# Kernel optimization log

Hardware: AMD Instinct MI355X
Metric: run time of the kernel (lower is better)

Reference implementation:

```python
import math
import jax, jax.numpy as jnp
from jax import lax
import numpy as np


D_MODEL = 1024
BATCH = 32
SEQ = 2048
DEPTH = 2
DEC_BATCH = 8
DEC_SEQ = 32
PAST_LEN = 1024

CHUNK = 64
Q_BLOCK = 128
DA_HEADS = 4
DA_HD = 64
DA_QK = 2 * DA_HD
DA_VD = 2 * DA_HD
DA_WIDTH = DA_HEADS * DA_VD
M_HEADS = 4
M_HD = 128
M_WIDTH = M_HEADS * M_HD
CONV_W = 4
D_FF = -(-8 * D_MODEL // (3 * 256)) * 256
IN_SIZES = (DA_HEADS * DA_QK, DA_HEADS * DA_QK, DA_WIDTH, 2 * M_WIDTH, M_WIDTH, 2 * M_HEADS, M_WIDTH)
IN_COLS = int(sum(IN_SIZES))
IN_SPLITS = tuple(int(v) for v in np.cumsum(IN_SIZES)[:-1])
ALPHA = (2 * DEPTH) ** 0.25
BETA = (8 * DEPTH) ** -0.25
LN_EPS = 1e-5
F32 = jnp.float32


def layer_norm(x, g=None, b=None):
    xf = x.astype(F32)
    mu = xf.mean(-1, keepdims=True)
    var = jnp.mean(jnp.square(xf - mu), -1, keepdims=True)
    y = (xf - mu) * lax.rsqrt(var + LN_EPS)
    if g is not None:
        y = y * g.astype(F32) + b.astype(F32)
    return y.astype(x.dtype)


def head_norm(h, g, center):
    hf = h.astype(F32)
    if center:
        hf = hf - hf.mean(-1, keepdims=True)
    y = hf * lax.rsqrt(jnp.mean(hf * hf, -1, keepdims=True) + LN_EPS)
    return y.reshape(*h.shape[:-2], -1) * g.astype(F32)


def alibi_slopes(n):
    return jnp.asarray([2.0 ** (-8.0 * (i + 1) / n) for i in range(n)], F32)


def diff_attention(q, k, v, q_pos, k_pos, lam):
    s = jnp.einsum('bqhcd,bkhcd->bhcqk', q.astype(F32), k.astype(F32)) * (DA_HD ** -0.5)
    dist = jnp.abs(q_pos[:, None] - k_pos[None, :]).astype(F32)
    bias = -alibi_slopes(DA_HEADS)[:, None, None, None] * dist
    visible = (k_pos[None, :] // CHUNK) <= (q_pos[:, None] // CHUNK)
    s = jnp.where(visible, s + bias, -jnp.inf)
    p = jax.nn.softmax(s, axis=-1)
    w = p[:, :, 0] - lam * p[:, :, 1]
    return jnp.einsum('bhqk,bkhd->bqhd', w, v.astype(F32))


def diff_attention_prompt(q, k, v, lam):
    B, S = q.shape[0], q.shape[1]
    nblk = S // Q_BLOCK
    k_pos = jnp.arange(S)
    qb = q.reshape(B, nblk, Q_BLOCK, *q.shape[2:]).swapaxes(0, 1)

    def one_block(args):
        q_blk, i = args
        q_pos = i * Q_BLOCK + jnp.arange(Q_BLOCK)
        return diff_attention(q_blk, k, v, q_pos, k_pos, lam)

    out = lax.map(one_block, (qb, jnp.arange(nblk)))
    return out.swapaxes(0, 1).reshape(B, S, DA_HEADS, DA_VD)


def mlstm_chunk(state, inp):
    C, n, m = state
    q, k, v, ig, lf = inp
    L = q.shape[1]
    b = jnp.cumsum(lf, axis=1)
    Dm = b[:, :, None, :] - b[:, None, :, :] + ig[:, None, :, :]
    causal = jnp.tril(jnp.ones((L, L), dtype=bool))
    Dm = jnp.where(causal[None, :, :, None], Dm, -jnp.inf)
    inter = b + m[:, None, :]
    m_t = jnp.maximum(inter, Dm.max(axis=2))
    w_intra = jnp.exp(Dm - m_t[:, :, None, :])
    w_inter = jnp.exp(inter - m_t)
    qk = jnp.einsum('bthd,bshd->btsh', q, k) * w_intra
    num = jnp.einsum('btsh,bshd->bthd', qk, v) + w_inter[..., None] * jnp.einsum('bhvd,bthd->bthv', C, q)
    den = qk.sum(axis=2) + w_inter * jnp.einsum('bhd,bthd->bth', n, q)
    h = num / jnp.maximum(jnp.abs(den), jnp.exp(-m_t))[..., None]
    bL = b[:, -1]
    dec_s = bL[:, None, :] - b + ig
    m_new = jnp.maximum(bL + m, dec_s.max(axis=1))
    ws = jnp.exp(dec_s - m_new[:, None, :])
    wc = jnp.exp(bL + m - m_new)
    C_new = wc[..., None, None] * C + jnp.einsum('bsh,bshv,bshd->bhvd', ws, v, k)
    n_new = wc[..., None] * n + jnp.einsum('bsh,bshd->bhd', ws, k)
    return (C_new, n_new, m_new), h


def mlstm_prompt(q, k, v, ig, lf):
    B, S = q.shape[0], q.shape[1]
    nc = S // CHUNK

    def chunks(a):
        return a.reshape(B, nc, CHUNK, *a.shape[2:]).swapaxes(0, 1)

    init = (jnp.zeros((B, M_HEADS, M_HD, M_HD), F32), jnp.zeros((B, M_HEADS, M_HD), F32),
            jnp.zeros((B, M_HEADS), F32))
    state, h = lax.scan(mlstm_chunk, init, (chunks(q), chunks(k), chunks(v), chunks(ig), chunks(lf)))
    return h.swapaxes(0, 1).reshape(B, S, M_HEADS, M_HD), state


def causal_conv(u, buf, w, b):
    T = u.shape[1]
    full = jnp.concatenate([buf.astype(u.dtype), u], axis=1)
    y = b
    for j in range(CONV_W):
        y = y + full[:, j:j + T] * w[j]
    return jax.nn.silu(y), full[:, -(CONV_W - 1):]


def trunk_layer(x, c, layer, attend, recur, conv_buf,
                w_ada, b_ada, w_in, b_if, conv_w, conv_b, lam_p, da_norm_w, m_norm_w,
                w_br_a, w_br_b, w_gate, b_gate, w_o, ln1_g, ln1_b, w_gu, w_down, ln2_g, ln2_b):
    B, T, _ = x.shape
    mod = jnp.einsum('bd,de->be', jax.nn.silu(c), w_ada) + b_ada
    sh1, sc1, g1, sh2, sc2, g2 = jnp.split(mod[:, None, :], 6, axis=-1)
    h = layer_norm(x) * (1 + sc1) + sh1
    z = jnp.einsum('btd,de->bte', h, w_in)
    a_q, a_k, a_v, m_qk, m_v, m_if, m_o = jnp.split(z, IN_SPLITS, axis=-1)
    aq = a_q.reshape(B, T, DA_HEADS, 2, DA_HD)
    ak = a_k.reshape(B, T, DA_HEADS, 2, DA_HD)
    av = a_v.reshape(B, T, DA_HEADS, DA_VD)
    lam_init = 0.8 - 0.6 * math.exp(-0.3 * layer)
    lp = lam_p.astype(F32)
    lam = jnp.exp(jnp.sum(lp[0] * lp[1])) - jnp.exp(jnp.sum(lp[2] * lp[3])) + lam_init
    a_out = attend(aq, ak, av, lam)
    qk_c, conv_state = causal_conv(m_qk, conv_buf, conv_w, conv_b)
    mq, mk = jnp.split(qk_c, 2, axis=-1)
    mq = mq.reshape(B, T, M_HEADS, M_HD).astype(F32)
    mk = mk.reshape(B, T, M_HEADS, M_HD).astype(F32) * (M_HD ** -0.5)
    mv = m_v.reshape(B, T, M_HEADS, M_HD).astype(F32)
    gates = (m_if + b_if).astype(F32)
    ig = gates[..., :M_HEADS]
    lf = jax.nn.log_sigmoid(gates[..., M_HEADS:])
    m_out, m_state = recur(mq, mk, mv, ig, lf)
    a_n = head_norm(a_out, da_norm_w, False) * (1.0 - lam_init)
    m_n = head_norm(m_out, m_norm_w, True) * jax.nn.sigmoid(m_o.astype(F32))
    y_a = a_n.astype(x.dtype) @ w_br_a
    y_b = m_n.astype(x.dtype) @ w_br_b
    g_a, g_b = jnp.split(jax.nn.sigmoid(h @ w_gate + b_gate), 2, axis=-1)
    mix = (g_a * y_a + g_b * y_b) @ w_o
    x = layer_norm(ALPHA * x + (1 + g1) * mix, ln1_g, ln1_b)
    h2 = layer_norm(x) * (1 + sc2) + sh2
    gt, up = jnp.split(h2 @ w_gu, 2, axis=-1)
    ffn = (jax.nn.silu(gt) * up) @ w_down
    x = layer_norm(ALPHA * x + (1 + g2) * ffn, ln2_g, ln2_b)
    k_rows = ak.reshape(B, T, DA_HEADS, DA_QK)
    return x.astype(c.dtype), k_rows, av, m_state, conv_state


def setup_inputs(seed: int = 0) -> dict:
    key = jax.random.key(seed)
    ks = iter(jax.random.split(key, 48))

    def nrm(shape, s):
        return jax.random.normal(next(ks), shape, F32) * s

    col_scale = np.ones((IN_COLS,), np.float32)
    off = np.cumsum((0,) + IN_SIZES)
    col_scale[off[2]:off[3]] = BETA
    col_scale[off[4]:off[5]] = BETA
    b_if = jnp.concatenate([nrm((DEPTH, M_HEADS), 0.1),
                            jnp.broadcast_to(jnp.linspace(3.0, 6.0, M_HEADS), (DEPTH, M_HEADS)) + nrm((DEPTH, M_HEADS), 0.1)], -1)
    return {
        'x_prompt': nrm((BATCH, SEQ, D_MODEL), 1.0),
        'x_sample': nrm((DEC_BATCH, DEC_SEQ, D_MODEL), 1.0),
        'c_prompt': nrm((BATCH, D_MODEL), 1.0),
        'c_sample': nrm((DEC_BATCH, D_MODEL), 1.0),
        'cache_attn_k': nrm((DEPTH, DEC_BATCH, PAST_LEN, DA_HEADS, DA_QK), 1.0),
        'cache_attn_v': nrm((DEPTH, DEC_BATCH, PAST_LEN, DA_HEADS, DA_VD), 0.5),
        'state_mlstm_C': nrm((DEPTH, DEC_BATCH, M_HEADS, M_HD, M_HD), 0.3),
        'state_mlstm_n': nrm((DEPTH, DEC_BATCH, M_HEADS, M_HD), 0.3),
        'state_mlstm_m': nrm((DEPTH, DEC_BATCH, M_HEADS), 1.0),
        'state_mlstm_conv': nrm((DEPTH, DEC_BATCH, CONV_W - 1, 2 * M_WIDTH), 1.0),
        'w_ada': nrm((DEPTH, D_MODEL, 6 * D_MODEL), 0.2 * D_MODEL ** -0.5),
        'b_ada': nrm((DEPTH, 6 * D_MODEL), 0.01),
        'w_in': nrm((DEPTH, D_MODEL, IN_COLS), D_MODEL ** -0.5) * jnp.asarray(col_scale),
        'b_if': b_if,
        'conv_w': nrm((DEPTH, CONV_W, 2 * M_WIDTH), CONV_W ** -0.5),
        'conv_b': nrm((DEPTH, 2 * M_WIDTH), 0.01),
        'lam_p': nrm((DEPTH, 4, DA_HD), 0.1),
        'da_norm_w': 1.0 + nrm((DEPTH, DA_WIDTH), 0.02),
        'm_norm_w': 1.0 + nrm((DEPTH, M_WIDTH), 0.02),
        'w_br_a': nrm((DEPTH, DA_WIDTH, D_MODEL), BETA * DA_WIDTH ** -0.5),
        'w_br_b': nrm((DEPTH, M_WIDTH, D_MODEL), BETA * M_WIDTH ** -0.5),
        'w_gate': nrm((DEPTH, D_MODEL, 2 * D_MODEL), D_MODEL ** -0.5),
        'b_gate': nrm((DEPTH, 2 * D_MODEL), 0.01),
        'w_o': nrm((DEPTH, D_MODEL, D_MODEL), BETA * D_MODEL ** -0.5),
        'ln1_g': 1.0 + nrm((DEPTH, D_MODEL), 0.02),
        'ln1_b': nrm((DEPTH, D_MODEL), 0.01),
        'w_gu': nrm((DEPTH, D_MODEL, 2 * D_FF), D_MODEL ** -0.5),
        'w_down': nrm((DEPTH, D_FF, D_MODEL), BETA * D_FF ** -0.5),
        'ln2_g': 1.0 + nrm((DEPTH, D_MODEL), 0.02),
        'ln2_b': nrm((DEPTH, D_MODEL), 0.01),
    }


def reference(x_prompt, x_sample, c_prompt, c_sample, cache_attn_k, cache_attn_v,
              state_mlstm_C, state_mlstm_n, state_mlstm_m, state_mlstm_conv,
              w_ada, b_ada, w_in, b_if, conv_w, conv_b, lam_p, da_norm_w, m_norm_w,
              w_br_a, w_br_b, w_gate, b_gate, w_o, ln1_g, ln1_b, w_gu, w_down, ln2_g, ln2_b):
    xp, xs = x_prompt, x_sample
    Bp = xp.shape[0]
    Bs, Ts = xs.shape[0], xs.shape[1]
    P = cache_attn_k.shape[2]
    kp_l, vp_l, Cp_l, np_l, mp_l, cvp_l = [], [], [], [], [], []
    ks_l, vs_l, Cs_l, ns_l, ms_l, cvs_l = [], [], [], [], [], []
    for l in range(DEPTH):
        weights = (w_ada[l], b_ada[l], w_in[l], b_if[l], conv_w[l], conv_b[l], lam_p[l], da_norm_w[l],
                   m_norm_w[l], w_br_a[l], w_br_b[l], w_gate[l], b_gate[l], w_o[l], ln1_g[l], ln1_b[l],
                   w_gu[l], w_down[l], ln2_g[l], ln2_b[l])
        conv0 = jnp.zeros((Bp, CONV_W - 1, 2 * M_WIDTH), xp.dtype)
        xp, k_new, v_new, (C_f, n_f, m_f), cv = trunk_layer(
            xp, c_prompt, l, diff_attention_prompt, mlstm_prompt, conv0, *weights)
        kp_l.append(k_new); vp_l.append(v_new); Cp_l.append(C_f); np_l.append(n_f); mp_l.append(m_f); cvp_l.append(cv)

        ck = cache_attn_k[l].reshape(Bs, P, DA_HEADS, 2, DA_HD)
        cvv = cache_attn_v[l]

        def attend_sample(q, k, v, lam, ck=ck, cvv=cvv):
            k_all = jnp.concatenate([ck.astype(k.dtype), k], axis=1)
            v_all = jnp.concatenate([cvv.astype(v.dtype), v], axis=1)
# ... rest of the reference not shown
```

## Files before the change

### kernel.hip

```cpp
#include <hip/hip_runtime.h>
#include <hip/hip_cooperative_groups.h>
#include <cstdio>
namespace cg = cooperative_groups;

#define DI __device__ __forceinline__
typedef unsigned short u16;
using bf16x8 = __attribute__((ext_vector_type(8))) short;
using f32x16 = __attribute__((ext_vector_type(16))) float;
#define MFMA(a, b, c) __builtin_amdgcn_mfma_f32_32x32x16_bf16((a), (b), (c), 0, 0, 0)

constexpr int TOKP = 65536, TOKS = 256, TOK = 65792;
constexpr int NTHR = 512;
constexpr float LN_EPS = 1e-5f;
constexpr float ALPHA = 1.41421356237f;
constexpr float LOG2E = 1.44269504089f;

constexpr size_t WS_WT_IN   = 0;
constexpr size_t WS_WT_GATE = WS_WT_IN + 2ull * 3584 * 1024 * 2;
constexpr size_t WS_WT_BRA  = WS_WT_GATE + 2ull * 2048 * 1024 * 2;
constexpr size_t WS_WT_BRB  = WS_WT_BRA + 2ull * 1024 * 512 * 2;
constexpr size_t WS_WT_O    = WS_WT_BRB + 2ull * 1024 * 512 * 2;
constexpr size_t WS_WT_GU   = WS_WT_O + 2ull * 1024 * 1024 * 2;
constexpr size_t WS_WT_DOWN = WS_WT_GU + 2ull * 5632 * 1024 * 2;
constexpr size_t WS_MOD     = WS_WT_DOWN + 2ull * 1024 * 2816 * 2;
// ... 72 lines not shown
constexpr int GS_STRIDE = 144;
constexpr int GS_STAGE = 512 * GS_STRIDE;
constexpr int GS_BASE = 64;

DI void gemm_mainloop(f32x16 (&acc)[4][2], const u16* __restrict__ A, int lda, const u16* __restrict__ Wt, int ldw, int K,
                      int m0, int n0, unsigned char* smem) {
  const int tid = otid(), lane = tid & 63, w = tid >> 6;
  const int wm = w >> 2, wn = w & 3, r = lane & 31, h = lane >> 5;
  const int lrow = tid >> 3, lcc = tid & 7;
  const u16* ap = A + (size_t)(m0 + lrow) * lda + lcc * 8;
  const int bn = n0 + 2 * (lrow & 31) + ((lrow >> 5) & 1);
  const u16* bp = Wt + (size_t)bn * ldw + lcc * 8;
  const size_t astep = (size_t)64 * lda, bstep = (size_t)64 * ldw;
  unsigned char* sbase = smem + GS_BASE;
  const int woff = lrow * GS_STRIDE + lcc * 16;
  const int nk = K >> 6;
  uint4 s0, s1, s2, s3, s4, s5, s6, s7, u0, u1, u2, u3, u4, u5, u6, u7;
  int kn = 1;
#define G_ADV() do { const int adv = (kn < nk) ? 64 : 0; ap += adv; bp += adv; ++kn; } while (0)
#define G_ISSUE_A() do { s0 = *(const uint4*)(ap); s1 = *(const uint4*)(ap + astep); s2 = *(const uint4*)(ap + 2 * astep); s3 = *(const uint4*)(ap + 3 * astep); \
    s4 = *(const uint4*)(bp); s5 = *(const uint4*)(bp + bstep); s6 = *(const uint4*)(bp + 2 * bstep); s7 = *(const uint4*)(bp + 3 * bstep); } while (0)
#define G_ISSUE_B() do { u0 = *(const uint4*)(ap); u1 = *(const uint4*)(ap + astep); u2 = *(const uint4*)(ap + 2 * astep); u3 = *(const uint4*)(ap + 3 * astep); \
    u4 = *(const uint4*)(bp); u5 = *(const uint4*)(bp + bstep); u6 = *(const uint4*)(bp + 2 * bstep); u7 = *(const uint4*)(bp + 3 * bstep); } while (0)
#define G_WRITE_A(sn) do { *(uint4*)((sn) + woff) = s0; *(uint4*)((sn) + woff + 64 * GS_STRIDE) = s1; *(uint4*)((sn) + woff + 128 * GS_STRIDE) = s2; \
    *(uint4*)((sn) + woff + 192 * GS_STRIDE) = s3; *(uint4*)((sn) + woff + 256 * GS_STRIDE) = s4; *(uint4*)((sn) + woff + 320 * GS_STRIDE) = s5; \
    *(uint4*)((sn) + woff + 384 * GS_STRIDE) = s6; *(uint4*)((sn) + woff + 448 * GS_STRIDE) = s7; } while (0)
#define G_WRITE_B(sn) do { *(uint4*)((sn) + woff) = u0; *(uint4*)((sn) + woff + 64 * GS_STRIDE) = u1; *(uint4*)((sn) + woff + 128 * GS_STRIDE) = u2; \
    *(uint4*)((sn) + woff + 192 * GS_STRIDE) = u3; *(uint4*)((sn) + woff + 256 * GS_STRIDE) = u4; *(uint4*)((sn) + woff + 320 * GS_STRIDE) = u5; \
    *(uint4*)((sn) + woff + 384 * GS_STRIDE) = u6; *(uint4*)((sn) + woff + 448 * GS_STRIDE) = u7; } while (0)
  const int aoff = (wm * 128 + r) * GS_STRIDE + h * 16;
  const int boff = (256 + wn * 64 + r) * GS_STRIDE + h * 16;
#define G_COMPUTE(st) do { _Pragma("unroll") for (int ks = 0; ks < 4; ++ks) {                                              \
      bf16x8 fa[4], fb[2];                                                                                               \
      _Pragma("unroll") for (int mi = 0; mi < 4; ++mi) fa[mi] = *(const bf16x8*)((st) + aoff + mi * 32 * GS_STRIDE + ks * 32); \
      fb[0] = *(const bf16x8*)((st) + boff + ks * 32);                                                                   \
      fb[1] = *(const bf16x8*)((st) + boff + 32 * GS_STRIDE + ks * 32);                                                  \
      _Pragma("unroll") for (int mi = 0; mi < 4; ++mi) {                                                                 \
        acc[mi][0] = MFMA(fa[mi], fb[0], acc[mi][0]);                                                                    \
        acc[mi][1] = MFMA(fa[mi], fb[1], acc[mi][1]);                                                                    \
      }                                                                                                                  \
      __builtin_amdgcn_sched_barrier(0);                                                                                 \
    } } while (0)
  G_ISSUE_A();
  G_WRITE_A(sbase);
  G_ADV(); G_ISSUE_A();
  G_ADV(); G_ISSUE_B();
  __syncthreads();
  for (int kt = 0; kt < nk; kt += 2) {
    G_WRITE_A(sbase + GS_STAGE);
    G_ADV(); G_ISSUE_A();
    __builtin_amdgcn_sched_barrier(0);
    G_COMPUTE(sbase);
    __syncthreads();
    G_WRITE_B(sbase);
    G_ADV(); G_ISSUE_B();
    __builtin_amdgcn_sched_barrier(0);
    G_COMPUTE(sbase + GS_STAGE);
    __syncthreads();
  }
#undef G_ADV
#undef G_ISSUE_A
#undef G_ISSUE_B
#undef G_WRITE_A
#undef G_WRITE_B
#undef G_COMPUTE
}

DI int rot_unused_(int) { return 0; }
DI bool tile_of(int i, int MT, int NT, int& mt, int& nt) {
  const int per = gridDim.x >> 3;
  const int L = i * (int)gridDim.x + (int)(blockIdx.x & 7) * per + (int)(blockIdx.x >> 3);
  if (L >= MT * NT) return false;
  const int nig = 8 * NT, gid = L / nig, fm = gid * 8, gsz = min(MT - fm, 8), rem = L - gid * nig;
  mt = fm + rem % gsz; nt = rem / gsz;
  return true;
}


template <class PF, class EF>
DI void gemm_stream(int lda, int ldw, int K, unsigned char* smem, PF ptrs, EF epi) {
  const int tid = otid(), lane = tid & 63, w = tid >> 6;
  const int wm = w >> 2, wn = w & 3, r = lane & 31, h = lane >> 5;
  unsigned char* sbase = smem + GS_BASE;
  constexpr int HS = 80, SLOT = 512 * HS;
  const int lrow4 = tid >> 2, lc4 = tid & 3;
  const int woff = lrow4 * HS + lc4 * 16;
  const int nh = K >> 5;
  const int brow4 = ((lrow4 >> 6) * 64) + 2 * (lrow4 & 31) + ((lrow4 >> 5) & 1);
  const unsigned oa0 = (unsigned)(lrow4 * lda + lc4 * 8) * 2u, oa1 = oa0 + (unsigned)(128 * lda) * 2u;
  const unsigned ob0 = (unsigned)(brow4 * ldw + lc4 * 8) * 2u, ob1 = ob0 + (unsigned)(128 * ldw) * 2u;
  const int aoff = (wm * 128 + r) * HS + h * 16;
  const int boff = (256 + wn * 64 + r) * HS + h * 16;
#define RAWBAR() do { asm volatile("s_waitcnt lgkmcnt(0)" ::: "memory"); __builtin_amdgcn_s_barrier(); asm volatile("" ::: "memory"); } while (0)
#define BAR0() do { asm volatile("" ::: "memory"); __builtin_amdgcn_s_barrier(); asm volatile("" ::: "memory"); } while (0)
  for (int it = 0;; ++it) {
    const char *ap, *bp;
    {
      const u16 *ta, *tb;
      if (!ptrs(it, ta, tb)) break;
      ap = (const char*)ta; bp = (const char*)tb;
    }
    f32x16 acc[4][2];
#pragma unroll
    for (int a = 0; a < 4; ++a)
#pragma unroll
      for (int b = 0; b < 2; ++b) zero16(acc[a][b]);
    uint4 s0, s1, s2, s3, u0, u1, u2, u3;
    int kn = 0;
#define H_ADV() do { const int adv = (kn + 1 < nh) ? 64 : 0; ap += adv; bp += adv; ++kn; } while (0)
#define H_ISSUE_A() do { s0 = *(const uint4*)(ap + oa0); s1 = *(const uint4*)(ap + oa1); s2 = *(const uint4*)(bp + ob0); s3 = *(const uint4*)(bp + ob1); } while (0)
#define H_ISSUE_B() do { u0 = *(const uint4*)(ap + oa0); u1 = *(const uint4*)(ap + oa1); u2 = *(const uint4*)(bp + ob0); u3 = *(const uint4*)(bp + ob1); } while (0)
#define H_WRITE_A(sl) do { *(uint4*)((sl) + woff) = s0; *(uint4*)((sl) + woff + 128 * HS) = s1; *(uint4*)((sl) + woff + 256 * HS) = s2; *(uint4*)((sl) + woff + 384 * HS) = s3; } while (0)
#define H_WRITE_B(sl) do { *(uint4*)((sl) + woff) = u0; *(uint4*)((sl) + woff + 128 * HS) = u1; *(uint4*)((sl) + woff + 256 * HS) = u2; *(uint4*)((sl) + woff + 384 * HS) = u3; } while (0)
#define H_READ(sl) do { _Pragma("unroll") for (int ks = 0; ks < 2; ++ks) {                                        \
      _Pragma("unroll") for (int mi = 0; mi < 4; ++mi) fa[ks][mi] = *(const bf16x8*)((sl) + aoff + mi * 32 * HS + ks * 32); \
      fb[ks][0] = *(const bf16x8*)((sl) + boff + ks * 32);                                                        \
      fb[ks][1] = *(const bf16x8*)((sl) + boff + 32 * HS + ks * 32); } } while (0)
#define H_MMA() do { _Pragma("unroll") for (int ks = 0; ks < 2; ++ks) { _Pragma("unroll") for (int mi = 0; mi < 4; ++mi) {  \
      acc[mi][0] = MFMA(fa[ks][mi], fb[ks][0], acc[mi][0]);                                                       \
      acc[mi][1] = MFMA(fa[ks][mi], fb[ks][1], acc[mi][1]); } } } while (0)
    H_ISSUE_A(); H_ADV(); H_ISSUE_B();
    H_WRITE_A(sbase);
    H_WRITE_B(sbase + SLOT);
    H_ADV(); H_ISSUE_A(); H_ADV(); H_ISSUE_B();
    __syncthreads();
    if (wm == 1) BAR0();
    int rs = 0, ws = 2;
#pragma unroll 1
    for (int hh = 0; hh < nh; hh += 2) {
      bf16x8 fa[2][4], fb[2][2];
      H_READ(sbase + rs * SLOT);
      H_WRITE_A(sbase + ws * SLOT);
      H_ADV(); H_ISSUE_A();
      __builtin_amdgcn_sched_barrier(0);
      RAWBAR();
      __builtin_amdgcn_sched_barrier(0);
      H_MMA();
      __builtin_amdgcn_sched_barrier(0);
      BAR0();
      rs = (rs == 2) ? 0 : rs + 1; ws = (ws == 2) ? 0 : ws + 1;
      H_READ(sbase + rs * SLOT);
      H_WRITE_B(sbase + ws * SLOT);
      H_ADV(); H_ISSUE_B();
      __builtin_amdgcn_sched_barrier(0);
      RAWBAR();
      __builtin_amdgcn_sched_barrier(0);
      H_MMA();
      __builtin_amdgcn_sched_barrier(0);
      BAR0();
      rs = (rs == 2) ? 0 : rs + 1; ws = (ws == 2) ? 0 : ws + 1;
    }
    if (wm == 0) BAR0();
    epi(it, acc);
#undef H_ADV
#undef H_ISSUE_A
#undef H_ISSUE_B
#undef H_WRITE_A
#undef H_WRITE_B
#undef H_READ
#undef H_MMA
  }
#undef RAWBAR
#undef BAR0
}

DI int map_row(int maptype, int s) {
  if (maptype == 1) return s < 3072 ? s : (s < 3080 ? -1 : s - 8);
  if (maptype == 2) return s < 2816 ? 2 * s : 2 * (s - 2816) + 1;
  return s;
}
DI void transpose_task(const float* __restrict__ src, int Nsrc, u16* __restrict__ dst, int dld, int maptype, int kt, int nt,
                       unsigned char* smem) {
  float* tile = (float*)(smem + 64);
  const int tid = otid();
  const int k0 = kt * 64, s0 = nt * 64;
#pragma unroll
  for (int i = 0; i < 2; ++i) {
    const int kr = (tid >> 4) + 32 * i, nc = (tid & 15) * 4;
    float4 v = make_float4(0.f, 0.f, 0.f, 0.f);
    if (s0 + nc < Nsrc) v = *(const float4*)(src + (size_t)(k0 + kr) * Nsrc + s0 + nc);
    tile[kr * 65 + nc + 0] = v.x; tile[kr * 65 + nc + 1] = v.y; tile[kr * 65 + nc + 2] = v.z; tile[kr * 65 + nc + 3] = v.w;
  }
  __syncthreads();
  {
    const int n = tid >> 3, kc = (tid & 7) * 8;
    const int s = s0 + n;
    const int dr = (s < Nsrc) ? map_row(maptype, s) : -1;
    if (dr >= 0) {
      uint4 o;
      o.x = pack2(tile[(kc + 0) * 65 + n], tile[(kc + 1) * 65 + n]);
      o.y = pack2(tile[(kc + 2) * 65 + n], tile[(kc + 3) * 65 + n]);
      o.z = pack2(tile[(kc + 4) * 65 + n], tile[(kc + 5) * 65 + n]);
      o.w = pack2(tile[(kc + 6) * 65 + n], tile[(kc + 7) * 65 + n]);
      *(uint4*)(dst + (size_t)dr * dld + k0 + kc) = o;
    }
  }
  __syncthreads();
}

DI void adaln_task(const Params& p, int task, unsigned char* smem) {
  const int bhalf = task & 1, cg_ = (task >> 1) % 96, l = (task >> 1) / 96;
  float* cs = (float*)(smem + 64);
  float* red = (float*)(smem + 64 + 20 * 1024 * 4);
  const int tid = otid();
  const float* cp = p.in[2]; const float* csm = p.in[3];
  for (int idx = tid; idx < 20 * 1024; idx += NTHR) {
    const int bb = idx >> 10, d = idx & 1023, b = bhalf * 20 + bb;
    const float c = b < 32 ? cp[b * 1024 + d] : csm[(b - 32) * 1024 + d];
    cs[idx] = siluf_(c);
  }
  __syncthreads();
  const int dseg = tid >> 6, e = cg_ * 64 + (tid & 63);
  const float* wp = p.in[10] + ((size_t)l * 1024 + dseg * 128) * 6144 + e;
  float acc[20];
#pragma unroll
  for (int i = 0; i < 20; ++i) acc[i] = 0.f;
  for (int d = 0; d < 128; ++d) {
    const float wv = wp[(size_t)d * 6144];
    const float* c0 = cs + dseg * 128 + d;
#pragma unroll
    for (int i = 0; i < 20; ++i) acc[i] += c0[i * 1024] * wv;
  }
#pragma unroll
  for (int i = 0; i < 20; ++i) red[(dseg * 20 + i) * 64 + (tid & 63)] = acc[i];
  __syncthreads();
  float* mod = (float*)(p.ws + WS_MOD);
  for (int idx = tid; idx < 20 * 64; idx += NTHR) {
    const int bb = idx >> 6, ec = idx & 63;
    float s = 0.f;
#pragma unroll
    for (int q = 0; q < 8; ++q) s += red[(q * 20 + bb) * 64 + ec];
    const int ee = cg_ * 64 + ec;
    mod[((size_t)l * 40 + bhalf * 20 + bb) * 6144 + ee] = s + p.in[11][l * 6144 + ee];
  }
  __syncthreads();
}

DI void prologue(const Params& p, unsigned char* smem) {
  const int WT_TASKS_L = 912 + 512 + 128 + 128 + 256 + 1408 + 704;
  const int N_WT = 2 * WT_TASKS_L;
  const int N_ADA = 384, N_CK = 512, N_CV = 2048;
  const int total = N_WT + N_ADA + N_CK + N_CV;
  for (int task = blockIdx.x; task < total; task += gridDim.x) {
    if (task < N_WT) {
      const int l = task / WT_TASKS_L; int t = task % WT_TASKS_L;
      if (t < 912) { transpose_task(p.in[12] + (size_t)l * 1024 * 3592, 3592, (u16*)(p.ws + WS_WT_IN) + (size_t)l * 3584 * 1024, 1024, 1, t / 57, t % 57, smem); continue; }
// ... 89 lines not shown
        for (int e = 0; e < 4; ++e) v[i * 4 + e] = v[i * 4 + e] * rstd * lg[i * 4 + e] + lb[i * 4 + e];
        *(float4*)(xr + i * 256 + lane * 4) = make_float4(v[i * 4 + 0], v[i * 4 + 1], v[i * 4 + 2], v[i * 4 + 3]);
      }
    }
    if (second) {
      float s = 0.f;
#pragma unroll
      for (int i = 0; i < 16; ++i) s += v[i];
      const float mean = wave_sum(s, lane) * (1.f / 1024.f);
      float q = 0.f;
#pragma unroll
      for (int i = 0; i < 16; ++i) { v[i] -= mean; q += v[i] * v[i]; }
      const float rstd = rsqrtf(wave_sum(q, lane) * (1.f / 1024.f) + LN_EPS);
#pragma unroll
      for (int i = 0; i < 4; ++i) {
#pragma unroll
        for (int e = 0; e < 4; ++e) v[i * 4 + e] = v[i * 4 + e] * rstd * msc[i * 4 + e] + msh[i * 4 + e];
        uint2 o; o.x = pack2(v[i * 4 + 0], v[i * 4 + 1]); o.y = pack2(v[i * 4 + 2], v[i * 4 + 3]);
        *(uint2*)(H + (size_t)row * 1024 + i * 256 + lane * 4) = o;
      }
      if (gates) {
        float g8[8];
#pragma unroll
        for (int j = 0; j < 8; ++j) {
          float s2 = 0.f;
#pragma unroll
          for (int i = 0; i < 4; ++i) {
            const float4 wv = *(const float4*)(wl + j * 1024 + i * 256 + lane * 4);
            s2 += v[i * 4] * wv.x + v[i * 4 + 1] * wv.y + v[i * 4 + 2] * wv.z + v[i * 4 + 3] * wv.w;
          }
          g8[j] = wave_sum(s2, lane) + bif[j];
        }
        if (lane == 0) {
          *(float4*)(gout + (size_t)row * 8) = make_float4(g8[0], g8[1], g8[2], g8[3]);
          *(float4*)(gout + (size_t)row * 8 + 4) = make_float4(g8[4], g8[5], g8[6], g8[7]);
        }
      }
    }
  };
  auto load_mod = [&](int row, float (&msh)[16], float (&msc)[16]) {
    const float* mb = mod + ((size_t)lm * 40 + batch_of_row(row)) * 6144;
#pragma unroll
    for (int i = 0; i < 4; ++i) {
      const float4 sh = *(const float4*)(mb + shi * 1024 + i * 256 + lane * 4);
      const float4 sc = *(const float4*)(mb + (shi + 1) * 1024 + i * 256 + lane * 4);
      msh[i * 4] = sh.x; msh[i * 4 + 1] = sh.y; msh[i * 4 + 2] = sh.z; msh[i * 4 + 3] = sh.w;
      msc[i * 4] = 1.f + sc.x; msc[i * 4 + 1] = 1.f + sc.y; msc[i * 4 + 2] = 1.f + sc.z; msc[i * 4 + 3] = 1.f + sc.w;
    }
  };
  for (int chunk = blockIdx.x * 8 + w; chunk < TOKP / 32; chunk += gridDim.x * 8) {
    const int row0 = chunk * 32;
    float msh[16], msc[16];
    if (second) load_mod(row0, msh, msc);
    const float* src0 = (mode == 0) ? p.in[0] + (size_t)row0 * 1024 : p.out + (size_t)row0 * 1024;
    float4 nx0 = *(const float4*)(src0 + lane * 4), nx1 = *(const float4*)(src0 + 256 + lane * 4);
    float4 nx2 = *(const float4*)(src0 + 512 + lane * 4), nx3 = *(const float4*)(src0 + 768 + lane * 4);
    for (int ri = 0; ri < 32; ++ri) {
      float v[16];
      v[0] = nx0.x; v[1] = nx0.y; v[2] = nx0.z; v[3] = nx0.w; v[4] = nx1.x; v[5] = nx1.y; v[6] = nx1.z; v[7] = nx1.w;
      v[8] = nx2.x; v[9] = nx2.y; v[10] = nx2.z; v[11] = nx2.w; v[12] = nx3.x; v[13] = nx3.y; v[14] = nx3.z; v[15] = nx3.w;
      {
        const float* sn = src0 + (size_t)(ri < 31 ? ri + 1 : 31) * 1024;
        nx0 = *(const float4*)(sn + lane * 4); nx1 = *(const float4*)(sn + 256 + lane * 4);
        nx2 = *(const float4*)(sn + 512 + lane * 4); nx3 = *(const float4*)(sn + 768 + lane * 4);
      }
      __builtin_amdgcn_sched_barrier(0);
      process(row0 + ri, v, msh, msc);
    }
  }
  if (w == 0) {
    for (int row = TOKP + blockIdx.x; row < TOK; row += gridDim.x) {
      float msh[16], msc[16];
      if (second) load_mod(row, msh, msc);
      const float* src = (mode == 0) ? p.in[1] + (size_t)(row - TOKP) * 1024 : p.out + (size_t)row * 1024;
      float v[16];
#pragma unroll
      for (int i = 0; i < 4; ++i) {
        const float4 t = *(const float4*)(src + i * 256 + lane * 4);
        v[i * 4 + 0] = t.x; v[i * 4 + 1] = t.y; v[i * 4 + 2] = t.z; v[i * 4 + 3] = t.w;
      }
      process(row, v, msh, msc);
    }
  }
}

constexpr int EP_LD = 264;
constexpr int EP_LDT = 68;
DI void zero_acc(f32x16 (&acc)[4][2]) {
#pragma unroll
  for (int a = 0; a < 4; ++a)
#pragma unroll
    for (int b = 0; b < 2; ++b) zero16(acc[a][b]);
}
DI void stage_rm(const f32x16& a0, const f32x16& a1, float* stg, int wm, int wn, int r, int h) {
#pragma unroll
  for (int i = 0; i < 16; ++i) *(float2*)(stg + (wm * 32 + crow(i, h)) * EP_LD + wn * 64 + 2 * r) = make_float2(a0[i], a1[i]);
}
DI void stage_tr(const f32x16& a0, const f32x16& a1, float* stg, int wm, int wn, int r, int h) {
#pragma unroll
  for (int g = 0; g < 4; ++g) {
    *(float4*)(stg + (wn * 64 + 2 * r) * EP_LDT + wm * 32 + 8 * g + 4 * h) = make_float4(a0[4 * g], a0[4 * g + 1], a0[4 * g + 2], a0[4 * g + 3]);
    *(float4*)(stg + (wn * 64 + 2 * r + 1) * EP_LDT + wm * 32 + 8 * g + 4 * h) = make_float4(a1[4 * g], a1[4 * g + 1], a1[4 * g + 2], a1[4 * g + 3]);
  }
}
DI int grow_of(int m0, int mi, int lr) { return m0 + (lr >> 5) * 128 + mi * 32 + (lr & 31); }
DI uint4 pack8f(const float4& a, const float4& b) {
  uint4 o; o.x = pack2(a.x, a.y); o.y = pack2(a.z, a.w); o.z = pack2(b.x, b.y); o.w = pack2(b.z, b.w); return o;
}

DI void write_tr(const Params& p, int l, int m0, int mi, const float* stg, int tid, int which, int chbase) {
  const bool prompt = m0 < TOKP;
#pragma unroll 1
  for (int q = 0; q < 4; ++q) {
    const int cid = q * NTHR + tid, ch = cid >> 3, tc = cid & 7;
    const float4 v0 = *(const float4*)(stg + ch * EP_LDT + tc * 8);
    const float4 v1 = *(const float4*)(stg + ch * EP_LDT + tc * 8 + 4);
    const int row0 = grow_of(m0, mi, tc * 8);
    const int chg = chbase + ch;
    u16* d;
    if (prompt) {
      const int b = row0 >> 11, t = row0 & 2047;
      if (which == 0) d = (u16*)(p.ws + WS_VTP) + ((size_t)b * 512 + chg) * 2048 + t;
      else if (which == 1) d = (u16*)(p.ws + WS_MQKT_P) + ((size_t)b * 1024 + chg) * 2048 + t;
      else d = (u16*)(p.ws + WS_MVT_P) + ((size_t)b * 512 + chg) * 2048 + t;
    } else {
      const int rs = row0 - TOKP, bs = rs >> 5, t = rs & 31;
      if (which == 0) d = (u16*)(p.ws + WS_VTS) + ((size_t)(l * 8 + bs) * 512 + chg) * 1056 + 1024 + t;
      else if (which == 1) d = (u16*)(p.ws + WS_MQKT_S) + ((size_t)bs * 1024 + chg) * 32 + t;
      else d = (u16*)(p.ws + WS_MVT_S) + ((size_t)bs * 512 + chg) * 32 + t;
    }
    *(uint4*)d = pack8f(v0, v1);
  }
}

DI void epi_in(const Params& p, int l, int m0, int n0, f32x16 (&acc)[4][2], unsigned char* smem) {
  const int tid = otid(), lane = tid & 63, w = tid >> 6;
  const int wm = w >> 2, wn = w & 3, r = lane & 31, h = lane >> 5;
  const bool prompt = m0 < TOKP;
  float* stg = (float*)(smem + GS_BASE + GS_STAGE);
  const int seg = n0 < 512 ? 0 : (n0 < 1024 ? 1 : (n0 < 1536 ? 2 : (n0 < 2560 ? 3 : (n0 < 3072 ? 4 : 5))));
  if (seg == 3) {
    const int ch = n0 - 1536 + wn * 64 + 2 * r;
#pragma unroll
    for (int mi = 0; mi < 4; ++mi) {
      const int rb = m0 + wm * 128 + mi * 32 + 4 * h;
#pragma unroll
      for (int i = 0; i < 16; ++i) {
        const int row = rb + (i & 3) + 8 * (i >> 2);
        if (prompt) {
          const int tt = row & 2047;
          if (tt >= 2045) *(float2*)(p.out + O_CVP + ((size_t)(l * 32 + (row >> 11)) * 3 + (tt - 2045)) * 1024 + ch) = make_float2(acc[mi][0][i], acc[mi][1][i]);
        } else {
          const int rs = row - TOKP, tt = rs & 31;
          if (tt >= 29) *(float2*)(p.out + O_CVS + ((size_t)(l * 8 + (rs >> 5)) * 3 + (tt - 29)) * 1024 + ch) = make_float2(acc[mi][0][i], acc[mi][1][i]);
        }
      }
    }
  }
#pragma unroll
  for (int mi = 0; mi < 4; ++mi) {
    if (seg == 0 || seg == 1 || seg == 2 || seg == 5) {
      __syncthreads();
      stage_rm(acc[mi][0], acc[mi][1], stg, wm, wn, r, h);
      __syncthreads();
#pragma unroll 1
      for (int q = 0; q < 4; ++q) {
// ... 10 lines not shown
          *(uint4*)((u16*)(p.ws + WS_MO) + (size_t)row * 512 + (n - 3072)) = pack8f(s0, s1);
        } else {
          const bool isk = seg == 1;
          const int nn = n - (isk ? 512 : 1024);
          float* of = p.out + (isk ? (prompt ? O_KP : O_KSM) : (prompt ? O_VP : O_VSM));
          const size_t orow = prompt ? ((size_t)l * TOKP + row) : ((size_t)l * TOKS + (row - TOKP));
          *(float4*)(of + orow * 512 + nn) = v0;
          *(float4*)(of + orow * 512 + nn + 4) = v1;
          if (isk) {
            u16* kd;
            if (prompt) kd = (u16*)(p.ws + WS_KB) + (size_t)row * 512 + nn;
            else { const int rs = row - TOKP; kd = (u16*)(p.ws + WS_KS) + ((size_t)(l * 8 + (rs >> 5)) * 1056 + 1024 + (rs & 31)) * 512 + nn; }
            *(uint4*)kd = pack8f(v0, v1);
          }
        }
      }
    }
    if (seg == 2 || seg == 3 || seg == 4) {
      __syncthreads();
      stage_tr(acc[mi][0], acc[mi][1], stg, wm, wn, r, h);
      __syncthreads();
      write_tr(p, l, m0, mi, stg, tid, seg == 2 ? 0 : (seg == 3 ? 1 : 2), n0 - (seg == 2 ? 1024 : (seg == 3 ? 1536 : 2560)));
    }
  }
  __syncthreads();
}

DI void phase_in_gate(const Params& p, int l, unsigned char* smem) {
  const int tid = otid(), lane = tid & 63, w = tid >> 6;
  const int wm = w >> 2, wn = w & 3, r = lane & 31, h = lane >> 5;
  const u16* H = (const u16*)(p.ws + WS_H);
  const u16* Win = (const u16*)(p.ws + WS_WT_IN) + (size_t)l * 3584 * 1024;
  const u16* Wg = (const u16*)(p.ws + WS_WT_GATE) + (size_t)l * 2048 * 1024;
  float* stg = (float*)(smem + GS_BASE + GS_STAGE);
  const int NT = 14 + 8, MT = 257;
  auto ptrs = [&](int it, const u16*& ap, const u16*& bp) -> bool {
    int mt, nt;
    if (!tile_of(it, MT, NT, mt, nt)) return false;
    ap = H + (size_t)(mt * 256) * 1024;
    bp = (nt < 14 ? Win + (size_t)(nt * 256) * 1024 : Wg + (size_t)((nt - 14) * 256) * 1024);
    return true;
  };
  auto epi = [&](int it, f32x16 (&acc)[4][2]) {
    const int tid = otid(), lane = tid & 63, w = tid >> 6;
    const int wm = w >> 2, wn = w & 3, r = lane & 31, h = lane >> 5;
    int mt, nt;
    tile_of(it, MT, NT, mt, nt);
    const int m0 = mt * 256;
    if (nt < 14) {
      epi_in(p, l, m0, nt * 256, acc, smem);
    } else {
      const int n0 = (nt - 14) * 256;
      u16* G = (u16*)(p.ws + WS_G);
#pragma unroll
      for (int mi = 0; mi < 4; ++mi) {
        __syncthreads();
        stage_rm(acc[mi][0], acc[mi][1], stg, wm, wn, r, h);
        __syncthreads();
#pragma unroll 1
        for (int q = 0; q < 4; ++q) {
          const int cid = q * NTHR + tid, lr = cid >> 5, c8 = (cid & 31) * 8;
          float4 v0 = *(const float4*)(stg + lr * EP_LD + c8);
          float4 v1 = *(const float4*)(stg + lr * EP_LD + c8 + 4);
          const int row = grow_of(m0, mi, lr), n = n0 + c8;
          const float4 b0 = *(const float4*)(p.in[22] + l * 2048 + n);
          const float4 b1 = *(const float4*)(p.in[22] + l * 2048 + n + 4);
          v0 = make_float4(sigmoidf_(v0.x + b0.x), sigmoidf_(v0.y + b0.y), sigmoidf_(v0.z + b0.z), sigmoidf_(v0.w + b0.w));
          v1 = make_float4(sigmoidf_(v1.x + b1.x), sigmoidf_(v1.y + b1.y), sigmoidf_(v1.z + b1.z), sigmoidf_(v1.w + b1.w));
          *(uint4*)(G + (size_t)row * 2048 + n) = pack8f(v0, v1);
        }
      }
      __syncthreads();
    }
  };
  gemm_stream(1024, 1024, 1024, smem, ptrs, epi);
}

DI void phase_mix(const Params& p, int l, unsigned char* smem) {
  const int tid = otid(), lane = tid & 63, w = tid >> 6;
  const int wm = w >> 2, wn = w & 3, r = lane & 31, h = lane >> 5;
  const u16* G = (const u16*)(p.ws + WS_G);
  u16* MIX = (u16*)(p.ws + WS_MIX);
  float* stg = (float*)(smem + GS_BASE + GS_STAGE);
  const int NT = 4, MT = 257;
  auto ptrs = [&](int it, const u16*& ap, const u16*& bp) -> bool {
    int mt, nt;
    if (!tile_of(it >> 1, MT, NT, mt, nt)) return false;
    const int half = it & 1;
    ap = (const u16*)(p.ws + (half ? WS_MN : WS_AN)) + (size_t)(mt * 256) * 512;
    bp = (const u16*)(p.ws + (half ? WS_WT_BRB : WS_WT_BRA)) + (size_t)l * 1024 * 512 + (size_t)(nt * 256) * 512;
    return true;
  };
  auto epi = [&](int it, f32x16 (&acc)[4][2]) {
    const int tid = otid(), lane = tid & 63, w = tid >> 6;
    const int wm = w >> 2, wn = w & 3, r = lane & 31, h = lane >> 5;
    int mt, nt;
    tile_of(it >> 1, MT, NT, mt, nt);
    const int half = it & 1;
    const int m0 = mt * 256, n0 = nt * 256;
#pragma unroll
    for (int mi = 0; mi < 4; ++mi) {
      __syncthreads();
      stage_rm(acc[mi][0], acc[mi][1], stg, wm, wn, r, h);
      __syncthreads();
#pragma unroll 1
      for (int q = 0; q < 4; ++q) {
        const int cid = q * NTHR + tid, lr = cid >> 5, c8 = (cid & 31) * 8;
        const float4 v0 = *(const float4*)(stg + lr * EP_LD + c8);
        const float4 v1 = *(const float4*)(stg + lr * EP_LD + c8 + 4);
        const int row = grow_of(m0, mi, lr), n = n0 + c8;
        const uint4 g = *(const uint4*)(G + (size_t)row * 2048 + half * 1024 + n);
        float4 o0 = make_float4(bflo(g.x) * v0.x, bfhi(g.x) * v0.y, bflo(g.y) * v0.z, bfhi(g.y) * v0.w);
        float4 o1 = make_float4(bflo(g.z) * v1.x, bfhi(g.z) * v1.y, bflo(g.w) * v1.z, bfhi(g.w) * v1.w);
        uint4* mp = (uint4*)(MIX + (size_t)row * 1024 + n);
        if (half) {
          const uint4 pr = *mp;
          o0.x += bflo(pr.x); o0.y += bfhi(pr.x); o0.z += bflo(pr.y); o0.w += bfhi(pr.y);
          o1.x += bflo(pr.z); o1.y += bfhi(pr.z); o1.z += bflo(pr.w); o1.w += bfhi(pr.w);
        }
        *mp = pack8f(o0, o1);
      }
    }
    __syncthreads();
  };
  gemm_stream(512, 512, 512, smem, ptrs, epi);
}

DI void phase_res(const Params& p, int l, int mode, unsigned char* smem) {
  const int tid = otid(), lane = tid & 63, w = tid >> 6;
  const int wm = w >> 2, wn = w & 3, r = lane & 31, h = lane >> 5;
  const float* mod = (const float*)(p.ws + WS_MOD);
  float* stg = (float*)(smem + GS_BASE + GS_STAGE);
  const int NT = 4, MT = 257;
  const int K = (mode == 0) ? 1024 : 2816;
  const u16* Ab = (const u16*)(p.ws + (mode == 0 ? WS_MIX : WS_ACT));
  const u16* Wb = (mode == 0) ? (const u16*)(p.ws + WS_WT_O) + (size_t)l * 1024 * 1024 : (const u16*)(p.ws + WS_WT_DOWN) + (size_t)l * 1024 * 2816;
  const int gi = (mode == 0) ? 2 : 5;
  auto ptrs = [&](int it, const u16*& ap, const u16*& bp) -> bool {
    int mt, nt;
    if (!tile_of(it, MT, NT, mt, nt)) return false;
    ap = Ab + (size_t)(mt * 256) * K;
    bp = Wb + (size_t)(nt * 256) * K;
    return true;
  };
  auto epi = [&](int it, f32x16 (&acc)[4][2]) {
    const int tid = otid(), lane = tid & 63, w = tid >> 6;
    const int wm = w >> 2, wn = w & 3, r = lane & 31, h = lane >> 5;
    int mt, nt;
    tile_of(it, MT, NT, mt, nt);
    const int m0 = mt * 256, n0 = nt * 256;
#pragma unroll
    for (int mi = 0; mi < 4; ++mi) {
      __syncthreads();
      stage_rm(acc[mi][0], acc[mi][1], stg, wm, wn, r, h);
      __syncthreads();
#pragma unroll 1
      for (int q = 0; q < 8; ++q) {
        const int cid = q * NTHR + tid, lr = cid >> 6, c4 = (cid & 63) * 4;
        const float4 v = *(const float4*)(stg + lr * EP_LD + c4);
        const int row = grow_of(m0, mi, lr), n = n0 + c4;
        const int b = batch_of_row(row);
        const float4 gg = *(const float4*)(mod + ((size_t)l * 40 + b) * 6144 + gi * 1024 + n);
        float* xr = p.out + (size_t)row * 1024 + n;
        const float* xs = (mode == 0 && l == 0) ? (row < TOKP ? p.in[0] + (size_t)row * 1024 + n : p.in[1] + (size_t)(row - TOKP) * 1024 + n) : xr;
        const float4 xv = *(const float4*)xs;
        *(float4*)xr = make_float4(ALPHA * xv.x + (1.f + gg.x) * v.x, ALPHA * xv.y + (1.f + gg.y) * v.y,
                                   ALPHA * xv.z + (1.f + gg.z) * v.z, ALPHA * xv.w + (1.f + gg.w) * v.w);
      }
    }
    __syncthreads();
  };
  gemm_stream(K, K, K, smem, ptrs, epi);
}

DI void phase_gu(const Params& p, int l, unsigned char* smem) {
  const int tid = otid(), lane = tid & 63, w = tid >> 6;
  const int wm = w >> 2, wn = w & 3, r = lane & 31, h = lane >> 5;
  u16* ACT = (u16*)(p.ws + WS_ACT);
  const u16* Hh = (const u16*)(p.ws + WS_H);
  const u16* Wb = (const u16*)(p.ws + WS_WT_GU) + (size_t)l * 5632 * 1024;
  float* stg = (float*)(smem + GS_BASE + GS_STAGE);
  const int NT = 22, MT = 257;
  auto ptrs = [&](int it, const u16*& ap, const u16*& bp) -> bool {
    int mt, nt;
    if (!tile_of(it, MT, NT, mt, nt)) return false;
    ap = Hh + (size_t)(mt * 256) * 1024;
    bp = Wb + (size_t)(nt * 256) * 1024;
    return true;
  };
  auto epi = [&](int it, f32x16 (&acc)[4][2]) {
    const int tid = otid(), lane = tid & 63, w = tid >> 6;
    const int wm = w >> 2, wn = w & 3, r = lane & 31, h = lane >> 5;
    int mt, nt;
    tile_of(it, MT, NT, mt, nt);
    const int m0 = mt * 256, n0 = nt * 256;
#pragma unroll
    for (int mi = 0; mi < 4; ++mi) {
      __syncthreads();
      stage_rm(acc[mi][0], acc[mi][1], stg, wm, wn, r, h);
      __syncthreads();
#pragma unroll 1
      for (int q = 0; q < 2; ++q) {
        const int cid = q * NTHR + tid, lr = cid >> 4, c16 = (cid & 15) * 16;
        const float4 v0 = *(const float4*)(stg + lr * EP_LD + c16);
        const float4 v1 = *(const float4*)(stg + lr * EP_LD + c16 + 4);
        const float4 v2 = *(const float4*)(stg + lr * EP_LD + c16 + 8);
        const float4 v3 = *(const float4*)(stg + lr * EP_LD + c16 + 12);
        const int row = grow_of(m0, mi, lr);
        uint4 o;
        o.x = pack2(siluf_(v0.x) * v0.y, siluf_(v0.z) * v0.w);
        o.y = pack2(siluf_(v1.x) * v1.y, siluf_(v1.z) * v1.w);
        o.z = pack2(siluf_(v2.x) * v2.y, siluf_(v2.z) * v2.w);
        o.w = pack2(siluf_(v3.x) * v3.y, siluf_(v3.z) * v3.w);
        *(uint4*)(ACT + (size_t)row * 2816 + (n0 >> 1) + (c16 >> 1)) = o;
      }
    }
    __syncthreads();
  };
  gemm_stream(1024, 1024, 1024, smem, ptrs, epi);
}

constexpr int AT_BASE = 64;
constexpr int AT_KBYTES = 64 * 272;
constexpr int AT_VBYTES = 128 * 136;
constexpr int AT_STAGE = AT_KBYTES + AT_VBYTES;

DI void attn_item(const Params& p, int l, int b, int head, int qt, float lam, float lam_init, unsigned char* smem) {
  const int tid = otid(), lane = tid & 63, w = tid >> 6, r = lane & 31, h = lane >> 5;
  const int comp = w & 1, rg = w >> 1;
  const bool prompt = b < 32;
  const int bs = b - 32;
  const u16* Kg = prompt ? (const u16*)(p.ws + WS_KB) + (size_t)b * 2048 * 512 : (const u16*)(p.ws + WS_KS) + (size_t)(l * 8 + bs) * 1056 * 512;
  const u16* Vg = prompt ? (const u16*)(p.ws + WS_VTP) + (size_t)b * 512 * 2048 : (const u16*)(p.ws + WS_VTS) + (size_t)(l * 8 + bs) * 512 * 1056;
  const int ldT = prompt ? 2048 : 1056;
  const int nkt = prompt ? 2 * qt + 2 : 17;
  const int nkeys = prompt ? 2048 : 1056;
  const int qtok0 = prompt ? b * 2048 + qt * 128 : TOKP + bs * 32;
  const int qpos0 = prompt ? qt * 128 : 1024;
  const bool active = prompt || rg == 0;
  const int my_nkt = prompt ? (rg < 2 ? nkt - 1 : nkt) : nkt;
  const u16* ZQ = (const u16*)(p.ws + WS_ZQ);
  bf16x8 qf[4];
  {
    const int qrow = active ? qtok0 + rg * 32 + r : qtok0;
#pragma unroll
    for (int ks = 0; ks < 4; ++ks) qf[ks] = *(const bf16x8*)(ZQ + (size_t)qrow * 512 + head * 128 + comp * 64 + ks * 16 + h * 8);
  }
  const float slope2 = exp2f(-2.f * (head + 1)) * LOG2E;
  const float c1 = 0.125f * LOG2E;
  const int qpos = qpos0 + rg * 32 + r;
  f32x16 O[4];
#pragma unroll
  for (int i = 0; i < 4; ++i) zero16(O[i]);
  float m_run = -INFINITY, l_run = 0.f;

// ... 589 lines not shown
```

Measured before the change: 8.552 ms.

## Use direct global-to-LDS loads in GEMM pipeline and split decode tail into micro-tiles

The streaming GEMM now loads A/B tiles with global_load_lds into a 4-slot, XOR-swizzled LDS ring, replacing the register-staged loads and LDS writes. It waits on vmcnt per stage instead of keeping extra registers in flight. The branch-merge and residual phases drop the partial 257th M tile, which held only the 256 decode-group tokens. Those tokens are handled by a separate split-K micro-GEMM pass that reduces partials in LDS. This is meant to cut VGPR pressure and LDS write instructions, and to avoid a mostly wasted tail tile, at the cost of a more complex wait/barrier protocol and an extra phase.

```diff
diff --git a/kernel.hip b/kernel.hip
--- a/kernel.hip
+++ b/kernel.hip
@@ -178,17 +178,31 @@
   const int tid = otid(), lane = tid & 63, w = tid >> 6;
   const int wm = w >> 2, wn = w & 3, r = lane & 31, h = lane >> 5;
   unsigned char* sbase = smem + GS_BASE;
-  constexpr int HS = 80, SLOT = 512 * HS;
-  const int lrow4 = tid >> 2, lc4 = tid & 3;
-  const int woff = lrow4 * HS + lc4 * 16;
+  constexpr int SLOT = 512 * 64;
   const int nh = K >> 5;
-  const int brow4 = ((lrow4 >> 6) * 64) + 2 * (lrow4 & 31) + ((lrow4 >> 5) & 1);
-  const unsigned oa0 = (unsigned)(lrow4 * lda + lc4 * 8) * 2u, oa1 = oa0 + (unsigned)(128 * lda) * 2u;
-  const unsigned ob0 = (unsigned)(brow4 * ldw + lc4 * 8) * 2u, ob1 = ob0 + (unsigned)(128 * ldw) * 2u;
-  const int aoff = (wm * 128 + r) * HS + h * 16;
-  const int boff = (256 + wn * 64 + r) * HS + h * 16;
+  const int c0 = (h ^ ((r >> 2) & 3)) * 16, c1 = c0 ^ 32;
+  const int aoff = (wm * 128 + r) * 64, boff = (256 + wn * 64 + r) * 64;
+  const int lr16 = lane >> 2, lchunk = (lane & 3) ^ ((lane >> 4) & 3);
+  const bool isB = w >= 4;
+  const unsigned goff = isB ? (unsigned)((((w - 4) * 64 + 2 * lr16) * ldw + lchunk * 8) * 2)
+                            : (unsigned)(((w * 64 + lr16) * lda + lchunk * 8) * 2);
+  const unsigned st1 = isB ? (unsigned)(32 * ldw * 2) : (unsigned)(16 * lda * 2);
+  const unsigned st2 = isB ? (unsigned)(1 * ldw * 2) : (unsigned)(32 * lda * 2);
+#define WAIT_V(n) asm volatile("s_waitcnt vmcnt(" #n ")" ::: "memory")
 #define RAWBAR() do { asm volatile("s_waitcnt lgkmcnt(0)" ::: "memory"); __builtin_amdgcn_s_barrier(); asm volatile("" ::: "memory"); } while (0)
 #define BAR0() do { asm volatile("" ::: "memory"); __builtin_amdgcn_s_barrier(); asm volatile("" ::: "memory"); } while (0)
+#define H_DMA(slotp) do { const char* gsrc_ = (isB ? bp : ap) + goff; unsigned char* ld_ = (slotp) + w * 4096;            \
+    __builtin_amdgcn_global_load_lds((const unsigned*)(gsrc_), (unsigned*)(ld_), 16, 0, 0);                                  \
+    __builtin_amdgcn_global_load_lds((const unsigned*)(gsrc_ + st1), (unsigned*)(ld_ + 1024), 16, 0, 0);                     \
+    __builtin_amdgcn_global_load_lds((const unsigned*)(gsrc_ + st2), (unsigned*)(ld_ + 2048), 16, 0, 0);                     \
+    __builtin_amdgcn_global_load_lds((const unsigned*)(gsrc_ + st2 + st1), (unsigned*)(ld_ + 3072), 16, 0, 0); } while (0)
+#define H_READ(sl) do { _Pragma("unroll") for (int mi = 0; mi < 4; ++mi) {                                                   \
+      fa[0][mi] = *(const bf16x8*)((sl) + aoff + mi * 2048 + c0); fa[1][mi] = *(const bf16x8*)((sl) + aoff + mi * 2048 + c1); } \
+    fb[0][0] = *(const bf16x8*)((sl) + boff + c0); fb[1][0] = *(const bf16x8*)((sl) + boff + c1);                            \
+    fb[0][1] = *(const bf16x8*)((sl) + boff + 2048 + c0); fb[1][1] = *(const bf16x8*)((sl) + boff + 2048 + c1); } while (0)
+#define H_MMA() do { _Pragma("unroll") for (int ks = 0; ks < 2; ++ks) { _Pragma("unroll") for (int mi = 0; mi < 4; ++mi) {  \
+      acc[mi][0] = MFMA(fa[ks][mi], fb[ks][0], acc[mi][0]);                                                       \
+      acc[mi][1] = MFMA(fa[ks][mi], fb[ks][1], acc[mi][1]); } } } while (0)
   for (int it = 0;; ++it) {
     const char *ap, *bp;
     {
@@ -201,63 +215,42 @@
     for (int a = 0; a < 4; ++a)
 #pragma unroll
       for (int b = 0; b < 2; ++b) zero16(acc[a][b]);
-    uint4 s0, s1, s2, s3, u0, u1, u2, u3;
-    int kn = 0;
-#define H_ADV() do { const int adv = (kn + 1 < nh) ? 64 : 0; ap += adv; bp += adv; ++kn; } while (0)
-#define H_ISSUE_A() do { s0 = *(const uint4*)(ap + oa0); s1 = *(const uint4*)(ap + oa1); s2 = *(const uint4*)(bp + ob0); s3 = *(const uint4*)(bp + ob1); } while (0)
-#define H_ISSUE_B() do { u0 = *(const uint4*)(ap + oa0); u1 = *(const uint4*)(ap + oa1); u2 = *(const uint4*)(bp + ob0); u3 = *(const uint4*)(bp + ob1); } while (0)
-#define H_WRITE_A(sl) do { *(uint4*)((sl) + woff) = s0; *(uint4*)((sl) + woff + 128 * HS) = s1; *(uint4*)((sl) + woff + 256 * HS) = s2; *(uint4*)((sl) + woff + 384 * HS) = s3; } while (0)
-#define H_WRITE_B(sl) do { *(uint4*)((sl) + woff) = u0; *(uint4*)((sl) + woff + 128 * HS) = u1; *(uint4*)((sl) + woff + 256 * HS) = u2; *(uint4*)((sl) + woff + 384 * HS) = u3; } while (0)
-#define H_READ(sl) do { _Pragma("unroll") for (int ks = 0; ks < 2; ++ks) {                                        \
-      _Pragma("unroll") for (int mi = 0; mi < 4; ++mi) fa[ks][mi] = *(const bf16x8*)((sl) + aoff + mi * 32 * HS + ks * 32); \
-      fb[ks][0] = *(const bf16x8*)((sl) + boff + ks * 32);                                                        \
-      fb[ks][1] = *(const bf16x8*)((sl) + boff + 32 * HS + ks * 32); } } while (0)
-#define H_MMA() do { _Pragma("unroll") for (int ks = 0; ks < 2; ++ks) { _Pragma("unroll") for (int mi = 0; mi < 4; ++mi) {  \
-      acc[mi][0] = MFMA(fa[ks][mi], fb[ks][0], acc[mi][0]);                                                       \
-      acc[mi][1] = MFMA(fa[ks][mi], fb[ks][1], acc[mi][1]); } } } while (0)
-    H_ISSUE_A(); H_ADV(); H_ISSUE_B();
-    H_WRITE_A(sbase);
-    H_WRITE_B(sbase + SLOT);
-    H_ADV(); H_ISSUE_A(); H_ADV(); H_ISSUE_B();
-    __syncthreads();
+    H_DMA(sbase); ap += 64; bp += 64;
+    H_DMA(sbase + SLOT); ap += 64; bp += 64;
+    H_DMA(sbase + 2 * SLOT); ap += 64; bp += 64;
+    WAIT_V(8);
+    BAR0();
     if (wm == 1) BAR0();
-    int rs = 0, ws = 2;
+    int rs = 0;
 #pragma unroll 1
-    for (int hh = 0; hh < nh; hh += 2) {
+    for (int hh = 0; hh < nh; ++hh) {
       bf16x8 fa[2][4], fb[2][2];
+      const int rem = nh - 2 - hh;
       H_READ(sbase + rs * SLOT);
-      H_WRITE_A(sbase + ws * SLOT);
-      H_ADV(); H_ISSUE_A();
+      if (hh + 3 < nh) { H_DMA(sbase + ((rs + 3) & 3) * SLOT); ap += 64; bp += 64; }
+      if (wm == 1) {
+        if (rem >= 2) WAIT_V(8); else if (rem == 1) WAIT_V(4); else WAIT_V(0);
+      }
       __builtin_amdgcn_sched_barrier(0);
       RAWBAR();
       __builtin_amdgcn_sched_barrier(0);
       H_MMA();
       __builtin_amdgcn_sched_barrier(0);
+      if (wm == 0) {
+        if (rem >= 2) WAIT_V(8); else if (rem == 1) WAIT_V(4); else WAIT_V(0);
+      }
       BAR0();
-      rs = (rs == 2) ? 0 : rs + 1; ws = (ws == 2) ? 0 : ws + 1;
-      H_READ(sbase + rs * SLOT);
-      H_WRITE_B(sbase + ws * SLOT);
-      H_ADV(); H_ISSUE_B();
-      __builtin_amdgcn_sched_barrier(0);
-      RAWBAR();
-      __builtin_amdgcn_sched_barrier(0);
-      H_MMA();
-      __builtin_amdgcn_sched_barrier(0);
-      BAR0();
-      rs = (rs == 2) ? 0 : rs + 1; ws = (ws == 2) ? 0 : ws + 1;
+      rs = (rs + 1) & 3;
     }
     if (wm == 0) BAR0();
     epi(it, acc);
-#undef H_ADV
-#undef H_ISSUE_A
-#undef H_ISSUE_B
-#undef H_WRITE_A
-#undef H_WRITE_B
+  }
+#undef WAIT_V
+#undef RAWBAR
+#undef BAR0
+#undef H_DMA
 #undef H_READ
 #undef H_MMA
-  }
-#undef RAWBAR
-#undef BAR0
 }
 
 DI int map_row(int maptype, int s) {
@@ -513,6 +506,29 @@
       process(row, v, msh, msc);
     }
   }
+}
+
+
+DI void micro_partial(f32x16& acc, const u16* A, int lda, const u16* Wt, int ldw, int K, int row0, int n0, int w, int r, int h) {
+  const int kb = w * (K >> 3), n16 = K >> 7;
+  const u16* ap = A + (size_t)(row0 + r) * lda + kb + h * 8;
+  const u16* bp = Wt + (size_t)(n0 + r) * ldw + kb + h * 8;
+#pragma unroll 4
+  for (int k = 0; k < n16; ++k) {
+    const bf16x8 a = *(const bf16x8*)(ap + k * 16);
+    const bf16x8 b = *(const bf16x8*)(bp + k * 16);
+    acc = MFMA(a, b, acc);
+  }
+}
+DI void micro_reduce_store(const f32x16& acc, float* red, int w, int lane) {
+#pragma unroll
+  for (int i = 0; i < 16; ++i) red[(w * 16 + i) * 64 + lane] = acc[i];
+}
+DI float micro_sum(const float* red, int i, int lane) {
+  float s = 0.f;
+#pragma unroll
+  for (int q = 0; q < 8; ++q) s += red[(q * 16 + i) * 64 + lane];
+  return s;
 }
 
 constexpr int EP_LD = 264;
@@ -689,7 +705,7 @@
   const u16* G = (const u16*)(p.ws + WS_G);
   u16* MIX = (u16*)(p.ws + WS_MIX);
   float* stg = (float*)(smem + GS_BASE + GS_STAGE);
-  const int NT = 4, MT = 257;
+  const int NT = 4, MT = 256;
   auto ptrs = [&](int it, const u16*& ap, const u16*& bp) -> bool {
     int mt, nt;
     if (!tile_of(it >> 1, MT, NT, mt, nt)) return false;
@@ -731,6 +747,30 @@
     __syncthreads();
   };
   gemm_stream(512, 512, 512, smem, ptrs, epi);
+  {
+    const int tid2 = otid(), lane = tid2 & 63, w = tid2 >> 6, r = lane & 31, h = lane >> 5;
+    float* red = (float*)(smem + 64);
+    for (int mtile = blockIdx.x; mtile < 256; mtile += gridDim.x) {
+      const int row0 = TOKP + (mtile >> 5) * 32, n0 = (mtile & 31) * 32;
+      f32x16 pa, pb;
+      zero16(pa); zero16(pb);
+      micro_partial(pa, (const u16*)(p.ws + WS_AN), 512, (const u16*)(p.ws + WS_WT_BRA) + (size_t)l * 1024 * 512, 512, 512, row0, n0, w, r, h);
+      micro_partial(pb, (const u16*)(p.ws + WS_MN), 512, (const u16*)(p.ws + WS_WT_BRB) + (size_t)l * 1024 * 512, 512, 512, row0, n0, w, r, h);
+      __syncthreads();
+      micro_reduce_store(pa, red, w, lane);
+      micro_reduce_store(pb, red + 8192, w, lane);
+      __syncthreads();
+#pragma unroll
+      for (int q = 0; q < 2; ++q) {
+        const int i = w + 8 * q;
+        const float sa = micro_sum(red, i, lane), sb = micro_sum(red + 8192, i, lane);
+        const int row = row0 + crow(i, h), n = n0 + r;
+        const float ga = bf2f(G[(size_t)row * 2048 + n]), gb = bf2f(G[(size_t)row * 2048 + 1024 + n]);
+        MIX[(size_t)row * 1024 + n] = f2bf(ga * sa + gb * sb);
+      }
+    }
+    __syncthreads();
+  }
 }
 
 DI void phase_res(const Params& p, int l, int mode, unsigned char* smem) {
@@ -738,7 +778,7 @@
   const int wm = w >> 2, wn = w & 3, r = lane & 31, h = lane >> 5;
   const float* mod = (const float*)(p.ws + WS_MOD);
   float* stg = (float*)(smem + GS_BASE + GS_STAGE);
-  const int NT = 4, MT = 257;
+  const int NT = 4, MT = 256;
   const int K = (mode == 0) ? 1024 : 2816;
   const u16* Ab = (const u16*)(p.ws + (mode == 0 ? WS_MIX : WS_ACT));
   const u16* Wb = (mode == 0) ? (const u16*)(p.ws + WS_WT_O) + (size_t)l * 1024 * 1024 : (const u16*)(p.ws + WS_WT_DOWN) + (size_t)l * 1024 * 2816;
@@ -778,6 +818,30 @@
     __syncthreads();
   };
   gemm_stream(K, K, K, smem, ptrs, epi);
+  {
+    const int tid2 = otid(), lane = tid2 & 63, w = tid2 >> 6, r = lane & 31, h = lane >> 5;
+    float* red = (float*)(smem + 64);
+    for (int mtile = blockIdx.x; mtile < 256; mtile += gridDim.x) {
+      const int row0 = TOKP + (mtile >> 5) * 32, n0 = (mtile & 31) * 32;
+      f32x16 pa;
+      zero16(pa);
+      micro_partial(pa, Ab, K, Wb, K, K, row0, n0, w, r, h);
+      __syncthreads();
+      micro_reduce_store(pa, red, w, lane);
+      __syncthreads();
+#pragma unroll
+      for (int q = 0; q < 2; ++q) {
+        const int i = w + 8 * q;
+        const float sa = micro_sum(red, i, lane);
+        const int row = row0 + crow(i, h), n = n0 + r;
+        const float gg = mod[((size_t)l * 40 + batch_of_row(row)) * 6144 + gi * 1024 + n];
+        float* xr = p.out + (size_t)row * 1024 + n;
+        const float xv = (mode == 0 && l == 0) ? p.in[1][(size_t)(row - TOKP) * 1024 + n] : *xr;
+        *xr = ALPHA * xv + (1.f + gg) * sa;
+      }
+    }
+    __syncthreads();
+  }
 }
 
 DI void phase_gu(const Params& p, int l, unsigned char* smem) {
```

New measurement: 8.353 ms. -2.3%, faster.
